# Kernel optimization log

Hardware: AMD Instinct MI355X
Metric: run time of the kernel (lower is better)

The kernel has to match this reference:

```python
"""Interleaved hybrid decoder trunk: 2 layers, each = pre-RMSNorm token mixer + pre-RMSNorm memory cross-attention + pre-RMSNorm squared-ReLU MLP, with plain residual adds and a final RMSNorm.

Layer i uses token mixer (i mod 2): mixer 0 = chunked causal gMLP spatial gating (16 head groups, 128x128 lower-triangular position mixing per group inside 128-token chunks); mixer 1 = S5-style complex-diagonal state-space layer (128 channel groups of 16, each driving a 64-dim complex diagonal state, ZOH discretisation, associative scan over positions) followed by a GLU.

Inputs: x (BATCH, SEQ, D_MODEL), mem (BATCH, 256, D_MODEL), plus parameters.
Output: (BATCH, SEQ, D_MODEL).
"""
import math
import jax, jax.numpy as jnp
from jax import lax

D_MODEL = 2048
BATCH = 2
SEQ = 4096
DEPTH = 2

N_MIXERS = 2
MEM_LEN = 256
CHUNK = 128
A_HEAD_DIM = 128
A_WIDTH = D_MODEL
A_HEADS = A_WIDTH // A_HEAD_DIM
B_GROUP = 16
B_STATE = 64
B_WIDTH = D_MODEL
B_GROUPS = B_WIDTH // B_GROUP
DT_MIN = 1e-3
DT_MAX = 1e-1
LAM_RE_MAX = -1e-4
X_HEADS = 4
X_HEAD_DIM = D_MODEL // X_HEADS
D_FF = 4 * D_MODEL
EPS = 1e-6


F32 = jnp.float32


def rms_norm(x, g):
    xf = x.astype(F32)
    y = xf * lax.rsqrt(jnp.mean(xf * xf, axis=-1, keepdims=True) + EPS)
    return (y * g.astype(F32)).astype(x.dtype)


def layer_norm(x, g, b):
    xf = x.astype(F32)
    mu = jnp.mean(xf, axis=-1, keepdims=True)
    var = jnp.mean(jnp.square(xf - mu), axis=-1, keepdims=True)
    y = (xf - mu) * lax.rsqrt(var + EPS)
    return (y * g.astype(F32) + b.astype(F32)).astype(x.dtype)


def chunked_gmlp(h, w_in, b_in, ln_g, ln_b, w_s, b_s, w_out):
    bsz, seq, _ = h.shape
    z = jax.nn.gelu(h @ w_in + b_in, approximate=False)
    u, v = jnp.split(z, 2, axis=-1)
    v = layer_norm(v, ln_g, ln_b)
    v = v.reshape(bsz, seq // CHUNK, CHUNK, A_HEADS, A_HEAD_DIM)
    causal = jnp.tril(jnp.ones((CHUNK, CHUNK), dtype=bool))
    w = jnp.where(causal[None], w_s, jnp.zeros((), w_s.dtype))
    s = jnp.einsum('hts,bnshd->bnthd', w, v) + jnp.swapaxes(b_s, 0, 1)[None, None, :, :, None]
    s = s.reshape(bsz, seq, A_WIDTH)
    return (u * s) @ w_out


def s5_glu(h, w_in, lam_re, lam_im, log_dt, bm_re, bm_im, cm_re, cm_im, d_skip, w_out, b_out):
    bsz, seq, _ = h.shape
    u = (h @ w_in).astype(F32).reshape(bsz, seq, B_GROUPS, B_GROUP)
    lam = lax.complex(jnp.minimum(lam_re.astype(F32), LAM_RE_MAX), lam_im.astype(F32))
    dt = jnp.exp(log_dt.astype(F32))[:, None]
    lam_bar = jnp.exp(lam * dt)
    bmat = lax.complex(bm_re.astype(F32), bm_im.astype(F32))
    b_bar = ((lam_bar - 1.0) / lam)[..., None] * bmat
    bu = jnp.einsum('gpc,bsgc->sbgp', b_bar, u.astype(jnp.complex64))
    a = jnp.broadcast_to(lam_bar[None, None], (seq, 1, B_GROUPS, B_STATE))

    def combine(left, right):
        a_l, b_l = left
        a_r, b_r = right
        return a_r * a_l, a_r * b_l + b_r

    _, states = lax.associative_scan(combine, (a, bu), axis=0)
    cmat = lax.complex(cm_re.astype(F32), cm_im.astype(F32))
    y = jnp.einsum('gcp,sbgp->bsgc', cmat, states).real + d_skip.astype(F32) * u
    y = jax.nn.gelu(y.reshape(bsz, seq, B_WIDTH), approximate=False).astype(h.dtype)
    val, gate = jnp.split(y @ w_out + b_out, 2, axis=-1)
    return val * jax.nn.sigmoid(gate)


def memory_attention(h, mem_n, w_q, w_kv, w_o):
    bsz, seq, _ = h.shape
    m = mem_n.shape[1]
    q = (h @ w_q).reshape(bsz, seq, X_HEADS, X_HEAD_DIM)
    k, v = jnp.split(mem_n @ w_kv, 2, axis=-1)
    k = k.reshape(bsz, m, X_HEADS, X_HEAD_DIM)
    v = v.reshape(bsz, m, X_HEADS, X_HEAD_DIM)
    scores = jnp.einsum('bshd,bmhd->bhsm', q, k).astype(F32) * (X_HEAD_DIM ** -0.5)
    p = jax.nn.softmax(scores, axis=-1).astype(v.dtype)
    o = jnp.einsum('bhsm,bmhd->bshd', p, v).reshape(bsz, seq, X_HEADS * X_HEAD_DIM)
    return o @ w_o


def squared_relu_mlp(h, w_up, w_down):
    return jnp.square(jax.nn.relu(h @ w_up)) @ w_down


def setup_inputs(seed: int = 0) -> dict:
    key = jax.random.key(seed)
    ks = iter(jax.random.split(key, 64))

    def nrm(shape, scale):
        return scale * jax.random.normal(next(ks), shape, F32)

    n_a = len(range(0, DEPTH, N_MIXERS))
    n_b = len(range(1, DEPTH, N_MIXERS))
    x = nrm((BATCH, SEQ, D_MODEL), 1.0)
    mem = nrm((BATCH, MEM_LEN, D_MODEL), 1.0)
    g_mix = 1.0 + nrm((DEPTH, D_MODEL), 0.02)
    g_xattn = 1.0 + nrm((DEPTH, D_MODEL), 0.02)
    g_mem = 1.0 + nrm((DEPTH, D_MODEL), 0.02)
    g_ff = 1.0 + nrm((DEPTH, D_MODEL), 0.02)
    g_final = 1.0 + nrm((D_MODEL,), 0.02)
    a_w_in = nrm((n_a, D_MODEL, 2 * A_WIDTH), D_MODEL ** -0.5)
    a_b_in = nrm((n_a, 2 * A_WIDTH), 0.02)
    a_ln_g = 1.0 + nrm((n_a, A_WIDTH), 0.02)
    a_ln_b = nrm((n_a, A_WIDTH), 0.02)
    a_w_s = nrm((n_a, A_HEADS, CHUNK, CHUNK), 0.5 * CHUNK ** -0.5)
    a_b_s = 1.0 + nrm((n_a, A_HEADS, CHUNK), 0.1)
    a_w_out = nrm((n_a, A_WIDTH, D_MODEL), A_WIDTH ** -0.5)
    b_w_in = nrm((n_b, D_MODEL, B_WIDTH), D_MODEL ** -0.5)
    n_idx = jnp.arange(B_STATE, dtype=F32)
    b_lam_re = -0.5 + nrm((n_b, B_GROUPS, B_STATE), 0.01)
    b_lam_im = math.pi * n_idx + nrm((n_b, B_GROUPS, B_STATE), 0.01)
    b_log_dt = jax.random.uniform(next(ks), (n_b, B_GROUPS), F32, math.log(DT_MIN), math.log(DT_MAX))
    b_bm_re = nrm((n_b, B_GROUPS, B_STATE, B_GROUP), (2 * B_GROUP) ** -0.5)
    b_bm_im = nrm((n_b, B_GROUPS, B_STATE, B_GROUP), (2 * B_GROUP) ** -0.5)
    b_cm_re = nrm((n_b, B_GROUPS, B_GROUP, B_STATE), B_STATE ** -0.5)
    b_cm_im = nrm((n_b, B_GROUPS, B_GROUP, B_STATE), B_STATE ** -0.5)
    b_d = nrm((n_b, B_GROUPS, B_GROUP), 1.0)
    b_w_out = nrm((n_b, B_WIDTH, 2 * D_MODEL), B_WIDTH ** -0.5)
    b_b_out = nrm((n_b, 2 * D_MODEL), 0.02)
    x_w_q = nrm((DEPTH, D_MODEL, D_MODEL), D_MODEL ** -0.5)
    x_w_kv = nrm((DEPTH, D_MODEL, 2 * D_MODEL), D_MODEL ** -0.5)
    x_w_o = nrm((DEPTH, D_MODEL, D_MODEL), D_MODEL ** -0.5)
    f_w_up = nrm((DEPTH, D_MODEL, D_FF), D_MODEL ** -0.5)
    f_w_down = nrm((DEPTH, D_FF, D_MODEL), D_FF ** -0.5)
    return {
        'x': x, 'mem': mem,
        'g_mix': g_mix, 'g_xattn': g_xattn, 'g_mem': g_mem, 'g_ff': g_ff, 'g_final': g_final,
        'a_w_in': a_w_in, 'a_b_in': a_b_in, 'a_ln_g': a_ln_g, 'a_ln_b': a_ln_b,
        'a_w_s': a_w_s, 'a_b_s': a_b_s, 'a_w_out': a_w_out,
        'b_w_in': b_w_in, 'b_lam_re': b_lam_re, 'b_lam_im': b_lam_im, 'b_log_dt': b_log_dt,
        'b_bm_re': b_bm_re, 'b_bm_im': b_bm_im, 'b_cm_re': b_cm_re, 'b_cm_im': b_cm_im,
        'b_d': b_d, 'b_w_out': b_w_out, 'b_b_out': b_b_out,
        'x_w_q': x_w_q, 'x_w_kv': x_w_kv, 'x_w_o': x_w_o,
        'f_w_up': f_w_up, 'f_w_down': f_w_down,
    }


def reference(x, mem, g_mix, g_xattn, g_mem, g_ff, g_final,
              a_w_in, a_b_in, a_ln_g, a_ln_b, a_w_s, a_b_s, a_w_out,
              b_w_in, b_lam_re, b_lam_im, b_log_dt, b_bm_re, b_bm_im, b_cm_re, b_cm_im,
              b_d, b_w_out, b_b_out,
              x_w_q, x_w_kv, x_w_o, f_w_up, f_w_down):
    for i in range(DEPTH):
        j = i // N_MIXERS
        h = rms_norm(x, g_mix[i])
        if i % N_MIXERS == 0:
            x = x + chunked_gmlp(h, a_w_in[j], a_b_in[j], a_ln_g[j], a_ln_b[j],
                                 a_w_s[j], a_b_s[j], a_w_out[j])
        else:
            x = x + s5_glu(h, b_w_in[j], b_lam_re[j], b_lam_im[j], b_log_dt[j],
                           b_bm_re[j], b_bm_im[j], b_cm_re[j], b_cm_im[j],
                           b_d[j], b_w_out[j], b_b_out[j])
        x = x + memory_attention(rms_norm(x, g_xattn[i]), rms_norm(mem, g_mem[i]),
                                 x_w_q[i], x_w_kv[i], x_w_o[i])
        x = x + squared_relu_mlp(rms_norm(x, g_ff[i]), f_w_up[i], f_w_down[i])
    return rms_norm(x, g_final)
```

## Files before the change

### kernel.hip

```cpp
#include <hip/hip_runtime.h>
#include <hip/hip_cooperative_groups.h>
#include <cstdio>
#include <cstdint>
namespace cg = cooperative_groups;
#define MK_N_LAUNCHES 1
namespace pg8 {
#define PG8_LAS __attribute__((address_space(3)))
typedef unsigned short bf16_t;
typedef short bf16x8 __attribute__((ext_vector_type(8)));
typedef float f32x4 __attribute__((ext_vector_type(4)));
typedef unsigned u32x4 __attribute__((ext_vector_type(4)));
constexpr int BM = 256, BK = 64, HALF = 128, HTB = HALF * BK * 2  , STAGE_BYTES = 8 * HTB, NXCD = 8, WGM = 8;

__host__ __device__ __forceinline__ int lds_byte(int r, int c) { const int st = (r >> 4) * 2 + (c >> 5), rr = r & 15, cc = c & 31, ob = rr * 64 + cc * 2; return st * 1024 + (ob ^ (((ob >> 9) & 1) << 5)); }
__host__ __device__ __forceinline__ void stage_rc(int b, int& R, int& C) { const int st = b / 1024, sb = b % 1024, swz = sb ^ (((sb >> 9) & 1) << 5); R = (st >> 1) * 16 + swz / 64; C = (st & 1) * 32 + (swz % 64) / 2; }
__host__ __device__ __forceinline__ int perm32(int rho) { const int n = rho >> 4, i = rho & 15; return 8 * (i >> 2) + 4 * n + (i & 3); }

struct Unit { int pm, pn; };
struct Gemm { const bf16_t* A; const bf16_t* Bt; int M, N, K; };

struct StaticOrder {
    int nM, nN, nwg, G, c;
    __host__ __device__ void init(int M, int N, int G_, int c_) { nM = M / BM; nN = N / BM; nwg = nM * nN; G = G_; c = c_; }
    __host__ __device__ bool next(int i, Unit& u) const {
        const long L = (long)i * G + c; if (L >= nwg) return false;
        int wgid = (int)L; { const int q = nwg / NXCD, r = nwg % NXCD, xcd = wgid % NXCD, off = wgid / NXCD; wgid = (xcd < r ? xcd * (q + 1) : r * (q + 1) + (xcd - r) * q) + off; }
        const int nig = WGM * nN, gid = wgid / nig, fm = gid * WGM, gsz = (nM - fm) < WGM ? (nM - fm) : WGM;
        u.pm = fm + ((wgid % nig) % gsz); u.pn = (wgid % nig) / gsz; return true;
    }
    __device__ __forceinline__ void a_ready(const Unit&) const {}
    __device__ __forceinline__ void done(const Unit&) const {}
};

__device__ __forceinline__ unsigned cvt_pk_bf16(float lo, float hi) { unsigned r; asm volatile("v_cvt_pk_bf16_f32 %0, %1, %2" : "=v"(r) : "v"(lo), "v"(hi)); return r; }
typedef float f32x2 __attribute__((ext_vector_type(2)));
__device__ __forceinline__ f32x2 gelu_pk(f32x2 v) {
    const f32x2 av = __builtin_elementwise_abs(v), d = av * 0.2316418882f + 1.0f;
    f32x2 t; t.x = __builtin_amdgcn_rcpf(d.x); t.y = __builtin_amdgcn_rcpf(d.y);
// ... 189 lines not shown
            const char* a2 = last ? nA : cA + (size_t)(t + 2) * kstep; const char* b2 = last ? nB : cB + (size_t)(t + 2) * kstep;
            const char* a3 = a2 + kstep; const char* b3 = b2 + kstep;
            if (last && has_next) S.a_ready(nxt);
            if constexpr (SP2) {
            PG8_LDB(B0, 0, 0); PG8_LDB(B1, 0, 1); PG8_SCHED; PG8_LDA(At, 0, 0); PG8_STAGE(PG8_SA(1, 1), a1 + hstep, voffA);
            PG8_WAIT_V(8); PG8_WAIT_L(0); PG8_BAR; PG8_MMA(0, 0, At, B0); PG8_MMA(0, 1, At, B1); PG8_BAR; PG8_SCHED;
            PG8_LDA(At, 0, 1); PG8_STAGE(PG8_SB(0, 0), b2, voffB); PG8_STAGE(PG8_SB(0, 1), b2 + hstep, voffB); PG8_STAGE(PG8_SA(0, 0), a2, voffA);
            PG8_WAIT_V(8); PG8_WAIT_L(0); PG8_BAR; PG8_MMA(1, 0, At, B0); PG8_MMA(1, 1, At, B1); PG8_BAR; PG8_SCHED;
            PG8_LDB(B0, 1, 0); PG8_LDB(B1, 1, 1); PG8_SCHED; PG8_LDA(At, 1, 0); PG8_STAGE(PG8_SA(0, 1), a2 + hstep, voffA);
            PG8_WAIT_V(8); PG8_WAIT_L(0); PG8_BAR; PG8_MMA(0, 0, At, B0); PG8_MMA(0, 1, At, B1); PG8_BAR; PG8_SCHED;
            PG8_LDA(At, 1, 1); PG8_STAGE(PG8_SB(1, 0), b3, voffB); PG8_STAGE(PG8_SB(1, 1), b3 + hstep, voffB); PG8_STAGE(PG8_SA(1, 0), a3, voffA);
            PG8_WAIT_V(8); PG8_WAIT_L(0); PG8_BAR; PG8_MMA(1, 0, At, B0); PG8_MMA(1, 1, At, B1); PG8_BAR; PG8_SCHED;
            } else {
            PG8_LDB(B0, 0, 0); PG8_SCHED; PG8_LDA(At, 0, 0); PG8_STAGE(PG8_SA(1, 1), a1 + hstep, voffA);
            PG8_WAIT_L(8); PG8_BAR; PG8_WAIT_L(0); PG8_MMA(0, 0, At, B0); PG8_BAR; PG8_SCHED;
            PG8_LDB(B1, 0, 1); PG8_STAGE(PG8_SB(0, 0), b2, voffB);
            PG8_BAR; PG8_WAIT_L(0); PG8_MMA(0, 1, At, B1); PG8_BAR;
            PG8_LDA(At, 0, 1); PG8_STAGE(PG8_SA(0, 0), a2, voffA);
            PG8_BAR; PG8_WAIT_L(0); PG8_MMA(1, 0, At, B0); PG8_BAR; PG8_SCHED;
            PG8_STAGE(PG8_SB(0, 1), b2 + hstep, voffB);
            PG8_WAIT_V(6); PG8_BAR; PG8_MMA(1, 1, At, B1); PG8_BAR;
            PG8_LDB(B0, 1, 0); PG8_SCHED; PG8_LDA(At, 1, 0); PG8_STAGE(PG8_SA(0, 1), a2 + hstep, voffA);
            PG8_WAIT_L(8); PG8_BAR; PG8_WAIT_L(0); PG8_MMA(0, 0, At, B0); PG8_BAR; PG8_SCHED;
            PG8_LDB(B1, 1, 1); PG8_STAGE(PG8_SB(1, 0), b3, voffB);
            PG8_BAR; PG8_WAIT_L(0); PG8_MMA(0, 1, At, B1); PG8_BAR;
            PG8_LDA(At, 1, 1); PG8_STAGE(PG8_SA(1, 0), a3, voffA);
            PG8_BAR; PG8_WAIT_L(0); PG8_MMA(1, 0, At, B0); PG8_BAR; PG8_SCHED;
            PG8_STAGE(PG8_SB(1, 1), b3 + hstep, voffB);
            PG8_WAIT_V(6); PG8_BAR; PG8_MMA(1, 1, At, B1); PG8_BAR;
            }
        }
        if constexpr (ALIGN_EPI) { if (wr == 0) PG8_BAR; }
        if constexpr (!Epi::AFTER_DRAIN) { Unit ue = cur; asm volatile("" : "+s"(ue.pm), "+s"(ue.pn));
            E(acc, ue, wr, wc, fr, fq); S.done(cur); }
        if (!has_next) break;
#pragma unroll
        for (int a = 0; a < 2; ++a)
#pragma unroll
            for (int b = 0; b < 2; ++b)
#pragma unroll
                for (int m = 0; m < 4; ++m)
#pragma unroll
                    for (int n = 0; n < 2; ++n) acc[a][b][m][n] = (f32x4){0.f, 0.f, 0.f, 0.f};
        cur = nxt; cA = nA; cB = nB; ++ui;
        if constexpr (ALIGN_EPI) { if (wr == 1) PG8_BAR; }
    }
    PG8_WAIT_V(0);
    if constexpr (!ALIGN_EPI) { if (wr == 0) PG8_BAR; }
    PG8_BAR;
    if constexpr (Epi::AFTER_DRAIN) { E.fused(acc, cur, wr, wc, fr, fq, lds, wid, lane); S.done(cur); }
#undef PG8_SA
#undef PG8_SB
#undef PG8_STAGE
#undef PG8_LDA
#undef PG8_LDB
#undef PG8_MMA
#undef PG8_WAIT_V
#undef PG8_WAIT_L
#undef PG8_BAR
#undef PG8_SCHED
}
}
#ifndef MK_N_LAUNCHES
#define MK_N_LAUNCHES 1
#endif
constexpr int BATCH = 2, SEQ = 4096, D = 2048, M = BATCH * SEQ, MEMLEN = 256, MROWS = BATCH * MEMLEN, FF = 8192;
constexpr int NWAVES = 8, NTHREADS = 512, NPH = 20;
// ... 1 lines not shown
constexpr size_t MiB = 1u << 20;
constexpr size_t WS_W_AIN = 2 * MiB, WS_W_AOUT = 18 * MiB, WS_W_BIN = 26 * MiB, WS_W_BOUT = 34 * MiB, WS_W_Q = 50 * MiB, WS_W_KV = 66 * MiB, WS_W_O = 98 * MiB, WS_W_UP = 114 * MiB, WS_W_DN = 178 * MiB;
constexpr size_t WS_XB = 242 * MiB, WS_MEMB = 274 * MiB, WS_KB = 276 * MiB, WS_VB = 280 * MiB, WS_VTB = 284 * MiB, WS_SSQ = 288 * MiB, WS_VST = 290 * MiB, WS_SSQM = 292 * MiB, WS_S5ST = 294 * MiB;
constexpr size_t WS_R = 304 * MiB, WS_END = 432 * MiB;
#define GAS __attribute__((address_space(1)))
#define LAS __attribute__((address_space(3)))
typedef unsigned short bf16;
typedef unsigned v4u __attribute__((ext_vector_type(4)));
typedef unsigned v2u __attribute__((ext_vector_type(2)));
typedef float f32x4 __attribute__((ext_vector_type(4)));
typedef float f32x2 __attribute__((ext_vector_type(2)));
typedef short bf16x8 __attribute__((ext_vector_type(8)));
#define LDS_WAIT() asm volatile("s_waitcnt lgkmcnt(0)" ::: "memory")
__device__ __forceinline__ unsigned f2bf(float f) { unsigned u = __builtin_bit_cast(unsigned, f); return (u + 0x7fffu + ((u >> 16) & 1u)) >> 16; }
__device__ __forceinline__ unsigned pk2(float lo, float hi) { return f2bf(lo) | (f2bf(hi) << 16); }
__device__ __forceinline__ float bflo(unsigned w) { return __builtin_bit_cast(float, w << 16); }
__device__ __forceinline__ float bfhi(unsigned w) { return __builtin_bit_cast(float, w & 0xffff0000u); }
__device__ __forceinline__ float wave_sum(float v) {
#pragma unroll
    for (int o = 1; o < 64; o <<= 1) v += __shfl_xor(v, o);
    return v;
}
__device__ __forceinline__ float wave_max(float v) {
#pragma unroll
    for (int o = 1; o < 64; o <<= 1) v = fmaxf(v, __shfl_xor(v, o));
    return v;
}
__device__ __forceinline__ float gelu_exact(float v) { return 0.5f * v * (1.0f + erff(v * 0.70710678118654752f)); }

struct Args { const float* in[30]; float* out; unsigned char* ws; int ph_lo, ph_hi; };
__device__ __forceinline__ const float* ka_in(int i) { const __attribute__((address_space(4))) char* ka = (const __attribute__((address_space(4))) char*)__builtin_amdgcn_kernarg_segment_ptr(); asm volatile("" : "+s"(ka)); return *(const float* const __attribute__((address_space(4)))*)(ka + 8 * i); }

__device__ __forceinline__ int glu_rowmap(int n) { return n < 2048 ? 32 * (n >> 4) + (n & 15) : 32 * ((n - 2048) >> 4) + 16 + (n & 15); }
__device__ __forceinline__ void conv_item(const float* W, int K, int N, const float* gk, int mode, bf16* WT, LAS float* scr, int item, int lane) {
    const int nblk = N >> 6, kb = item / nblk, nb = item - kb * nblk, k0 = 64 * kb, n0 = 64 * nb;
    f32x4 v[16];
#pragma unroll
    for (int i = 0; i < 16; ++i) { const int kk = 4 * i + (lane >> 4); v[i] = *(const f32x4*)(W + (size_t)(k0 + kk) * N + n0 + 4 * (lane & 15)); }
#pragma unroll
    for (int i = 0; i < 16; ++i) { const int kk = 4 * i + (lane >> 4); const float s = gk ? gk[k0 + kk] : 1.0f; LAS float* d = scr + kk * 65 + 4 * (lane & 15);
        d[0] = v[i][0] * s; d[1] = v[i][1] * s; d[2] = v[i][2] * s; d[3] = v[i][3] * s; }
    LDS_WAIT();
    const int c = lane & 7;
#pragma unroll
    for (int j = 0; j < 8; ++j) { const int n = (lane >> 3) + 8 * j; const LAS float* s = scr + (8 * c) * 65 + n;
        v4u o; o.x = pk2(s[0 * 65], s[1 * 65]); o.y = pk2(s[2 * 65], s[3 * 65]); o.z = pk2(s[4 * 65], s[5 * 65]); o.w = pk2(s[6 * 65], s[7 * 65]);
        const int nr = mode ? glu_rowmap(n0 + n) : (n0 + n);
        *(v4u*)(WT + (size_t)nr * K + k0 + 8 * c) = o; }
    LDS_WAIT();
}
__device__ __forceinline__ void row_to_bf16(const float* xrow, bf16* orow, float* ssqrow, int lane) {
    f32x4 v[8]; float s = 0.f;
#pragma unroll
    for (int j = 0; j < 8; ++j) { v[j] = ((const f32x4*)xrow)[lane + 64 * j]; s += (v[j][0] * v[j][0] + v[j][1] * v[j][1]) + (v[j][2] * v[j][2] + v[j][3] * v[j][3]); }
    s = wave_sum(s);
#pragma unroll
    for (int j = 0; j < 8; ++j) { v2u w; w.x = pk2(v[j][0], v[j][1]); w.y = pk2(v[j][2], v[j][3]); ((v2u*)orow)[lane + 64 * j] = w; }
    if (lane < 32) ssqrow[lane] = (lane == 0) ? s : 0.f;
}
__device__ __forceinline__ void p0_prologue(unsigned char* ws, LAS unsigned char* lds, int wave, int lane) {
    LAS float* scr = (LAS float*)(lds + wave * 16640);
    const int gw = blockIdx.x * NWAVES + wave, NGW = gridDim.x * NWAVES;
    constexpr int NITEMS = 30720;
    for (int it0 = gw; it0 < NITEMS; it0 += NGW) {
        int r = __builtin_amdgcn_readfirstlane(it0);
        const float* W; const float* g = nullptr; bf16* WT; int K = 2048, N = 2048, mode = 0;
        if (r < 2048) { W = ka_in(7); g = ka_in(2); WT = (bf16*)(ws + WS_W_AIN); N = 4096; }
        else if ((r -= 2048) < 1024) { W = ka_in(13); WT = (bf16*)(ws + WS_W_AOUT); }
        else if ((r -= 1024) < 1024) { W = ka_in(14); g = ka_in(2) + 2048; WT = (bf16*)(ws + WS_W_BIN); }
        else if ((r -= 1024) < 2048) { W = ka_in(23); WT = (bf16*)(ws + WS_W_BOUT); N = 4096; mode = 1; }
        else if ((r -= 2048) < 2048) { const int i = r >> 10; r &= 1023; W = ka_in(25) + (size_t)i * 2048 * 2048; g = ka_in(3) + i * 2048; WT = (bf16*)(ws + WS_W_Q + i * 8 * MiB); }
        else if ((r -= 2048) < 4096) { const int i = r >> 11; r &= 2047; W = ka_in(26) + (size_t)i * 2048 * 4096; g = ka_in(4) + i * 2048; WT = (bf16*)(ws + WS_W_KV + i * 16 * MiB); N = 4096; }
        else if ((r -= 4096) < 2048) { const int i = r >> 10; r &= 1023; W = ka_in(27) + (size_t)i * 2048 * 2048; WT = (bf16*)(ws + WS_W_O + i * 8 * MiB); }
        else if ((r -= 2048) < 8192) { const int i = r >> 12; r &= 4095; W = ka_in(28) + (size_t)i * 2048 * 8192; g = ka_in(5) + i * 2048; WT = (bf16*)(ws + WS_W_UP + i * 32 * MiB); N = 8192; }
        else { r -= 8192; const int i = r >> 12; r &= 4095; W = ka_in(29) + (size_t)i * 8192 * 2048; WT = (bf16*)(ws + WS_W_DN + i * 32 * MiB); K = 8192; }
        conv_item(W, K, N, g, mode, WT, scr, r, lane);
    }
    for (int m = gw; m < M + MROWS; m += NGW) {
        if (m < M) row_to_bf16(ka_in(0) + (size_t)m * D, (bf16*)(ws + WS_XB) + (size_t)m * D, (float*)(ws + WS_SSQ) + (size_t)m * 64, lane);
        else { const int r = m - M; row_to_bf16(ka_in(1) + (size_t)r * D, (bf16*)(ws + WS_MEMB) + (size_t)r * D, (float*)(ws + WS_SSQM) + (size_t)r * 64, lane); }
    }
}
__device__ __forceinline__ void final_norm(float* x, const float* g, int wave, int lane) {
    const int gw = blockIdx.x * NWAVES + wave, NGW = gridDim.x * NWAVES;
    for (int m = gw; m < M; m += NGW) { f32x4* xr = (f32x4*)(x + (size_t)m * D); f32x4 v[8]; float s = 0.f;
#pragma unroll
        for (int j = 0; j < 8; ++j) { v[j] = xr[lane + 64 * j]; s += (v[j][0] * v[j][0] + v[j][1] * v[j][1]) + (v[j][2] * v[j][2] + v[j][3] * v[j][3]); }
        const float rs = 1.0f / sqrtf(wave_sum(s) * (1.0f / D) + 1e-6f);
#pragma unroll
        for (int j = 0; j < 8; ++j) { const f32x4 gv = ((const f32x4*)g)[lane + 64 * j]; xr[lane + 64 * j] = v[j] * rs * gv; } }
}
__device__ __forceinline__ void gating_simple(LAS unsigned char* lds, const bf16* z, const float* vst, const float* ln_g, const float* ln_b, const float* w_s, const float* b_s, bf16* gbuf, int tid) {
    LAS float* vln = (LAS float*)lds;
    LAS float* Wl = (LAS float*)(lds + 65536);
    LAS float* mu = (LAS float*)(lds + 65536 + 128 * 129 * 4);
    LAS float* rsd = mu + 128;
    for (int unit = blockIdx.x; unit < 1024; unit += gridDim.x) {
        const int h = unit & 15, tok0 = (unit >> 4) * 128;
        if (tid < 128) { const float* p = vst + (size_t)(tok0 + tid) * 64; float s1 = 0.f, s2 = 0.f;
#pragma unroll 8
            for (int i = 0; i < 32; ++i) { s1 += p[2 * i]; s2 += p[2 * i + 1]; }
            const float mean = s1 * (1.0f / 2048.0f), var = s2 * (1.0f / 2048.0f) - mean * mean; mu[tid] = mean; rsd[tid] = 1.0f / sqrtf(var + 1e-6f); }
        __syncthreads();
        { const int s = tid >> 2, db = (tid & 3) * 32; const float mean = mu[s], rs = rsd[s];
            const bf16* vp = z + (size_t)(tok0 + s) * 4096 + 2048 + h * 128 + db;
#pragma unroll
            for (int q = 0; q < 4; ++q) { const v4u w = *(const v4u*)(vp + 8 * q); const float* gp = ln_g + h * 128 + db + 8 * q; const float* bp = ln_b + h * 128 + db + 8 * q; LAS float* o = vln + s * 128 + db + 8 * q;
                o[0] = (bflo(w.x) - mean) * rs * gp[0] + bp[0]; o[1] = (bfhi(w.x) - mean) * rs * gp[1] + bp[1]; o[2] = (bflo(w.y) - mean) * rs * gp[2] + bp[2]; o[3] = (bfhi(w.y) - mean) * rs * gp[3] + bp[3];
                o[4] = (bflo(w.z) - mean) * rs * gp[4] + bp[4]; o[5] = (bfhi(w.z) - mean) * rs * gp[5] + bp[5]; o[6] = (bflo(w.w) - mean) * rs * gp[6] + bp[6]; o[7] = (bfhi(w.w) - mean) * rs * gp[7] + bp[7]; }
            const float* wp = w_s + ((size_t)h * 128 + s) * 128 + db;
#pragma unroll
            for (int q = 0; q < 8; ++q) { const f32x4 w4 = *(const f32x4*)(wp + 4 * q); LAS float* o = Wl + s * 129 + db + 4 * q; o[0] = w4[0]; o[1] = w4[1]; o[2] = w4[2]; o[3] = w4[3]; } }
        __syncthreads();
        { const int t = tid >> 2, d0 = (tid & 3) * 32, tmax = t | 15; float acc[32];
// ... 333 lines not shown
#pragma unroll
                for (int ks = 0; ks < 8; ++ks) { if (2 * ks <= t1 || 2 * ks <= t0) {
                    const int s = 2 * ks + (fq >> 1);
                    const bf16x8 bfr = *(const LAS bf16x8*)(UI + (((s * 64 + 16 * nf + fr) * 2 + (fq & 1)) * 16));
                    if (2 * ks <= t0) { bf16x8 tf = (bf16x8){0, 0, 0, 0, 0, 0, 0, 0}; if (s <= t0) tf = *(const LAS bf16x8*)(KST + ((t0 - s) * 16 + fr) * 16 + 8 * (fq & 1)); acc0 = __builtin_amdgcn_mfma_f32_16x16x32_bf16(tf, bfr, acc0, 0, 0, 0); }
                    if (2 * ks <= t1) { bf16x8 tf = (bf16x8){0, 0, 0, 0, 0, 0, 0, 0}; if (s <= t1) tf = *(const LAS bf16x8*)(KST + ((t1 - s) * 16 + fr) * 16 + 8 * (fq & 1)); acc1 = __builtin_amdgcn_mfma_f32_16x16x32_bf16(tf, bfr, acc1, 0, 0, 0); } } }
#pragma unroll
                for (int ks = 0; ks < 4; ++ks) { const bf16x8 xf = *(const LAS bf16x8*)(XP + (16 * nf + fr) * 136 + 32 * ks + 8 * fq);
                    acc0 = __builtin_amdgcn_mfma_f32_16x16x32_bf16(CM[0][ks], xf, acc0, 0, 0, 0); acc1 = __builtin_amdgcn_mfma_f32_16x16x32_bf16(CM[1][ks], xf, acc1, 0, 0, 0); }
#pragma unroll
                for (int ti = 0; ti < 2; ++ti) { const int t = ti ? t1 : t0; const f32x4 a = ti ? acc1 : acc0; const int n = 16 * nf + fr;
                    const v2u uw = *(const LAS v2u*)(UI + (((t * 64 + n) * 2 + (fq >> 1)) * 16) + 8 * (fq & 1));
                    const pg8::f32x2 g0 = pg8::gelu_pk((pg8::f32x2){a[0] + dsk[0] * bflo(uw.x), a[1] + dsk[1] * bfhi(uw.x)}), g1 = pg8::gelu_pk((pg8::f32x2){a[2] + dsk[2] * bflo(uw.y), a[3] + dsk[3] * bfhi(uw.y)});
                    v2u ow; ow.x = pg8::cvt_pk_bf16(g0.x, g0.y); ow.y = pg8::cvt_pk_bf16(g1.x, g1.y);
                    *(v2u*)(yb + (size_t)(b * SEQ + q * 1024 + 16 * n + t) * 2048 + 16 * g + 4 * fq) = ow; } }
        }
    }
    __syncthreads();
}
#ifndef EN
#define EN(k) 1
#endif
template <int PH> __device__ __forceinline__ void run_phase(unsigned char* ws, float* X, LAS unsigned char* lds, int wave, int lane) {
    const int G = gridDim.x, bx = blockIdx.x;
    bf16* XB = (bf16*)(ws + WS_XB); float* SSQ = (float*)(ws + WS_SSQ);
    bf16* R0 = (bf16*)(ws + WS_R);
    constexpr int layer = (PH >= 10) ? 1 : 0;
    if constexpr (!EN(PH)) { return; }
    else if constexpr (PH == 0) p0_prologue(ws, lds, wave, lane);
    else if constexpr (PH == 1) {
        if (bx < 64) { const int i = bx >> 5;
            pg8::Gemm g{(const pg8::bf16_t*)(ws + WS_MEMB), (const pg8::bf16_t*)(ws + WS_W_KV + (size_t)i * 16 * MiB), MROWS, 4096, 2048}; pg8::StaticOrder S; S.init(MROWS, 4096, 32, bx & 31);
            pg8::EpiKV E{(pg8::bf16_t*)(ws + WS_KB + (size_t)i * 2 * MiB), (pg8::bf16_t*)(ws + WS_VB + (size_t)i * 2 * MiB), (pg8::bf16_t*)(ws + WS_VTB + (size_t)i * 2 * MiB), (const float*)(ws + WS_SSQM)};
            pg8::gemm_phase<pg8::EpiKV, pg8::StaticOrder, true, true>(lds, g, S, E, wave, lane); }
    } else if constexpr (PH == 2) {
        pg8::Gemm g{XB, (const pg8::bf16_t*)(ws + WS_W_AIN), M, 4096, 2048}; pg8::StaticOrder S; S.init(M, 4096, G, bx);
        pg8::EpiAct<1, true> E{R0, 4096, ka_in(8), SSQ, 32, 1.0f, (float*)(ws + WS_VST), 8};
        pg8::gemm_phase<pg8::EpiAct<1, true>, pg8::StaticOrder, true, true>(lds, g, S, E, wave, lane);
    } else if constexpr (PH == 3) {
#if defined(GATING_SIMPLE)
        gating_simple(lds, R0, (const float*)(ws + WS_VST), ka_in(9), ka_in(10), ka_in(11), ka_in(12), R0 + (size_t)M * 4096, wave * 64 + lane);
#else
        gating_mfma(lds, R0, (const float*)(ws + WS_VST), ka_in(9), ka_in(10), ka_in(11), ka_in(12), R0 + (size_t)M * 4096, wave, lane);
#endif
    }
    else if constexpr (PH == 4 || PH == 7 || PH == 9 || PH == 16 || PH == 18) {
        const pg8::bf16_t* A; const pg8::bf16_t* W; int K = 2048; const float* base = X;
        if constexpr (PH == 4) { A = R0 + (size_t)M * 4096; W = (const pg8::bf16_t*)(ws + WS_W_AOUT); base = ka_in(0); }
        else if constexpr (PH == 7 || PH == 16) { A = R0 + (size_t)M * 2048; W = (const pg8::bf16_t*)(ws + WS_W_O + (size_t)layer * 8 * MiB); }
        else { A = R0; W = (const pg8::bf16_t*)(ws + WS_W_DN + (size_t)layer * 32 * MiB); K = 8192; }
        pg8::Gemm g{A, W, M, 2048, K}; pg8::StaticOrder S; S.init(M, 2048, G, bx);
        pg8::EpiRes E{base, X, XB, SSQ};
        pg8::gemm_phase<pg8::EpiRes, pg8::StaticOrder, true, true>(lds, g, S, E, wave, lane);
    } else if constexpr (PH == 5 || PH == 14 || PH == 10) {
        const pg8::bf16_t* W = (PH == 10) ? (const pg8::bf16_t*)(ws + WS_W_BIN) : (const pg8::bf16_t*)(ws + WS_W_Q + (size_t)layer * 8 * MiB);
        pg8::Gemm g{XB, W, M, 2048, 2048}; pg8::StaticOrder S; S.init(M, 2048, G, bx);
        pg8::EpiAct<0, false> E{R0, 2048, nullptr, SSQ, (PH == 14) ? 64 : 32, (PH == 10) ? 1.0f : 0.044194173824159216f * 1.4426950408889634f, nullptr, 0};
        pg8::gemm_phase<pg8::EpiAct<0, false>, pg8::StaticOrder, true, true>(lds, g, S, E, wave, lane);
    } else if constexpr (PH == 6 || PH == 15) {
#if defined(ATTN_SIMPLE)
        attn_simple(lds, R0, (const bf16*)(ws + WS_KB + (size_t)layer * 2 * MiB), (const bf16*)(ws + WS_VB + (size_t)layer * 2 * MiB), R0 + (size_t)M * 2048, wave, lane);
#else
        attn_mfma(lds, R0, (const bf16*)(ws + WS_KB + (size_t)layer * 2 * MiB), (const bf16*)(ws + WS_VTB + (size_t)layer * 2 * MiB), R0 + (size_t)M * 2048, wave, lane);
#endif
    }
    else if constexpr (PH == 8 || PH == 17) {
        pg8::Gemm g{XB, (const pg8::bf16_t*)(ws + WS_W_UP + (size_t)layer * 32 * MiB), M, FF, 2048}; pg8::StaticOrder S; S.init(M, FF, G, bx);
        pg8::EpiAct<2, false> E{R0, FF, nullptr, SSQ, 32, 1.0f, nullptr, 0};
        pg8::gemm_phase<pg8::EpiAct<2, false>, pg8::StaticOrder, true, true>(lds, g, S, E, wave, lane);
    } else if constexpr (PH == 11) {
#if defined(S5_SIMPLE)
        s5_pass_a(R0, (f32x2*)(ws + WS_S5ST), wave, lane);
#endif
    } else if constexpr (PH == 12) {
#if defined(S5_SIMPLE)
        s5_pass_c(lds, R0, (const f32x2*)(ws + WS_S5ST), R0 + (size_t)M * 2048, wave, lane);
#else
        s5_mfma(lds, R0, R0 + (size_t)M * 2048, wave, lane);
#endif
    }
    else if constexpr (PH == 13) {
        pg8::Gemm g{R0 + (size_t)M * 2048, (const pg8::bf16_t*)(ws + WS_W_BOUT), M, 4096, 2048}; pg8::StaticOrder S; S.init(M, 4096, G, bx);
        pg8::EpiGlu E{X, X, XB, SSQ, ka_in(24)};
        pg8::gemm_phase<pg8::EpiGlu, pg8::StaticOrder, true, true>(lds, g, S, E, wave, lane);
    } else if constexpr (PH == 19) final_norm(X, ka_in(6), wave, lane);
}
__device__ __forceinline__ int lane_id() { int l; asm volatile("v_mbcnt_lo_u32_b32 %0, -1, 0\n\tv_mbcnt_hi_u32_b32 %0, -1, %0" : "=v"(l)); return l; }

#define XB_TMO      128
#define XB_XCNT(j)  (256  + 64 * (j))
#define XB_XSUB(j)  (1280 + 64 * (j))
#define XB_XGEN(j)  (2304 + 64 * (j))
#define XB_TOP      3328
#define XB_TOPGEN   3392
#define XCD_BAR_WORDS 3456
#define XB_SPIN_CAP (1u << 22)
__device__ __forceinline__ unsigned xb_ld(unsigned* p)              { return __hip_atomic_load(p, __ATOMIC_RELAXED, __HIP_MEMORY_SCOPE_AGENT); }
__device__ __forceinline__ unsigned xb_add(unsigned* p, unsigned v) { return __hip_atomic_fetch_add(p, v, __ATOMIC_RELAXED, __HIP_MEMORY_SCOPE_AGENT); }
__device__ __forceinline__ unsigned xb_xcc_id() { return (unsigned)__builtin_amdgcn_s_getreg((3 << 11) | 20) & 0xFu; }
#define XB_SPIN(cond, bar) do { unsigned _sp = 0; while (cond) { __builtin_amdgcn_s_sleep(1); \
    if ((++_sp & 255u) == 0u) { if (xb_ld(&(bar)[XB_TMO])) break; if (_sp > XB_SPIN_CAP) { atomicAdd(&(bar)[XB_TMO], 1u); break; } } } } while (0)
__device__ __forceinline__ void xcd_barrier_complete(unsigned* bar, unsigned x, unsigned& nloc, unsigned& nx) {
    const unsigned G = gridDim.x * gridDim.y * gridDim.z;
    unsigned sum, cnt, mine, sp = 0u;
    for (;;) {
        sum = 0u; cnt = 0u; mine = 0u;
#pragma unroll
        for (unsigned j = 0; j < 16; ++j) { const unsigned c = xb_ld(&bar[XB_XCNT(j)]); sum += c; cnt += (c > 0u) ? 1u : 0u; mine = (j == x) ? c : mine; }
        if (sum == G) break;
        __builtin_amdgcn_s_sleep(1);
        if ((++sp & 255u) == 0u) { if (xb_ld(&bar[XB_TMO])) break; if (sp > XB_SPIN_CAP) { atomicAdd(&bar[XB_TMO], 1u); break; } }
    }
    nloc = mine > 0u ? mine : 1u; nx = cnt > 0u ? cnt : 1u;
}
__device__ __forceinline__ void xcd_barrier(unsigned* bar, volatile LAS unsigned* st, bool is_t0) {
    asm volatile("s_waitcnt vmcnt(0)" ::: "memory");
    __syncthreads();
// ... 9 lines not shown
            asm volatile("s_waitcnt vmcnt(0)" ::: "memory");
            const unsigned og = xb_add(&bar[XB_TOP], 1u);
            const unsigned tg = og / nx;
            if (og + 1u == (tg + 1u) * nx) xb_add(&bar[XB_TOPGEN], 1u);
            else XB_SPIN(xb_ld(&bar[XB_TOPGEN]) == tg, bar);
            __builtin_amdgcn_fence(__ATOMIC_ACQUIRE, "agent");
            xb_add(&bar[XB_XGEN(x)], 1u);
            asm volatile("s_waitcnt vmcnt(0)" ::: "memory");
        } else {
            XB_SPIN(xb_ld(&bar[XB_XGEN(x)]) == gen, bar);
            __builtin_amdgcn_fence(__ATOMIC_ACQUIRE, "agent");
            asm volatile("s_waitcnt vmcnt(0)" ::: "memory");
        }
    }
    __syncthreads();
}

__global__ void __launch_bounds__(NTHREADS, 2) trunk_fwd(Args args) {
    extern __shared__ __attribute__((aligned(16))) unsigned char lds_raw[];
    LAS unsigned char* lds = (LAS unsigned char*)lds_raw;
    const int wave = __builtin_amdgcn_readfirstlane((int)threadIdx.x >> 6);
    const int lo = args.ph_lo, hi = args.ph_hi;
    unsigned* bar = (unsigned*)args.ws + 4096;
    volatile LAS unsigned* st = (volatile LAS unsigned*)(lds + LDS_BYTES - 64);
#if MK_N_LAUNCHES == 1
    { const int l0 = lane_id(); if (wave == 0 && l0 < 2) st[l0] = 0u; __syncthreads(); if (wave == 0 && l0 == 0) (void)xb_add(&bar[XB_XCNT(xb_xcc_id())], 1u); }
#define GRID_BAR(k) do { if ((k) == 1) cg::this_grid().sync(); else xcd_barrier(bar, st, wave == 0 && lane_id() == 0); } while (0)
#else
#define GRID_BAR(k) do { } while (0)
#endif
#ifndef DUP_PH
#define DUP_PH -1
#endif
#define PHASE(k) if (lo <= (k) && (k) < hi) { if ((k) > lo) GRID_BAR(k); run_phase<k>(args.ws, args.out, lds, wave, lane_id()); if ((k) == DUP_PH) { GRID_BAR(2); run_phase<k>(args.ws, args.out, lds, wave, lane_id()); } }
    PHASE(0) PHASE(1) PHASE(2) PHASE(3) PHASE(4) PHASE(5) PHASE(6) PHASE(7) PHASE(8) PHASE(9)
    PHASE(10)
#if defined(S5_SIMPLE)
    PHASE(11)
#endif
    PHASE(12) PHASE(13) PHASE(14) PHASE(15) PHASE(16) PHASE(17) PHASE(18) PHASE(19)
#undef PHASE
}

extern "C" void kernel_launch(void* const* d_in, const int* in_sizes, int n_in, void* d_out, int out_size, void* d_ws, size_t ws_size, hipStream_t stream) {
    static int grid = 0;
    if (grid == 0) {
        if (n_in != 30 || out_size != M * D || ws_size < WS_END) { fprintf(stderr, "kernel_launch: unexpected shapes (n_in %d out %d ws %zu)\n", n_in, out_size, ws_size); grid = -1; return; }
        int dev = 0, cus = 0, per_cu = 0;
        if (hipGetDevice(&dev) != hipSuccess || hipDeviceGetAttribute(&cus, hipDeviceAttributeMultiprocessorCount, dev) != hipSuccess) { grid = -1; return; }
        if (hipFuncSetAttribute((const void*)trunk_fwd, hipFuncAttributeMaxDynamicSharedMemorySize, LDS_BYTES) != hipSuccess) { fprintf(stderr, "kernel_launch: hipFuncSetAttribute failed\n"); grid = -1; return; }
        if (hipOccupancyMaxActiveBlocksPerMultiprocessor(&per_cu, (const void*)trunk_fwd, NTHREADS, LDS_BYTES) != hipSuccess || per_cu < 1) { fprintf(stderr, "kernel_launch: occupancy query says %d\n", per_cu); grid = -1; return; }
        grid = cus;
    }
    if (grid < 0) return;
    if (hipMemsetAsync(d_ws, 0, 65536, stream) != hipSuccess) { fprintf(stderr, "kernel_launch: memset failed\n"); return; }
    Args a{};
    for (int i = 0; i < 30; ++i) a.in[i] = (const float*)d_in[i];
    a.out = (float*)d_out; a.ws = (unsigned char*)d_ws;
#if MK_N_LAUNCHES == 1
    a.ph_lo = 0; a.ph_hi = NPH;
    void* kargs[] = {&a};
    hipError_t e = hipLaunchCooperativeKernel((const void*)trunk_fwd, dim3(grid), dim3(NTHREADS), kargs, LDS_BYTES, stream);
    if (e != hipSuccess) fprintf(stderr, "kernel_launch: cooperative launch failed: %s\n", hipGetErrorString(e));
#else
    for (int ph = 0; ph < NPH; ++ph) { a.ph_lo = ph; a.ph_hi = ph + 1; hipLaunchKernelGGL(trunk_fwd, dim3(grid), dim3(NTHREADS), LDS_BYTES, stream, a); }
#endif
}
```

Baseline: 2.057 ms.

## Split weight conversion across phases and double-buffer conversion loads

The fp32-to-bf16 weight transpose/convert work is split so only the first-layer weights are converted in the prologue. The remaining items are converted in phase 1, alongside the memory KV GEMM, by blocks not used for it. Each wave's conversion loop now double-buffers global loads, fetching the next tile while finishing the current one. This shortens the serial prologue and hides load latency, at the cost of more registers and a hard-coded split point. A disabled GEMM probe path and an asm register barrier in the epilogue are also added.

```diff
diff --git a/kernel.hip b/kernel.hip
--- a/kernel.hip
+++ b/kernel.hip
@@ -4,6 +4,7 @@
 #include <cstdint>
 namespace cg = cooperative_groups;
 #define MK_N_LAUNCHES 1
+#define PG8_SP2V true
 namespace pg8 {
 #define PG8_LAS __attribute__((address_space(3)))
 typedef unsigned short bf16_t;
@@ -259,7 +260,7 @@
         }
         if constexpr (ALIGN_EPI) { if (wr == 0) PG8_BAR; }
         if constexpr (!Epi::AFTER_DRAIN) { Unit ue = cur; asm volatile("" : "+s"(ue.pm), "+s"(ue.pn));
-            E(acc, ue, wr, wc, fr, fq); S.done(cur); }
+            int fre = fr, fqe = fq; asm volatile("" : "+v"(fre), "+v"(fqe)); E(acc, ue, wr, wc, fre, fqe); S.done(cur); }
         if (!has_next) break;
 #pragma unroll
         for (int a = 0; a < 2; ++a)
@@ -327,22 +328,54 @@
 __device__ __forceinline__ const float* ka_in(int i) { const __attribute__((address_space(4))) char* ka = (const __attribute__((address_space(4))) char*)__builtin_amdgcn_kernarg_segment_ptr(); asm volatile("" : "+s"(ka)); return *(const float* const __attribute__((address_space(4)))*)(ka + 8 * i); }
 
 __device__ __forceinline__ int glu_rowmap(int n) { return n < 2048 ? 32 * (n >> 4) + (n & 15) : 32 * ((n - 2048) >> 4) + 16 + (n & 15); }
-__device__ __forceinline__ void conv_item(const float* W, int K, int N, const float* gk, int mode, bf16* WT, LAS float* scr, int item, int lane) {
-    const int nblk = N >> 6, kb = item / nblk, nb = item - kb * nblk, k0 = 64 * kb, n0 = 64 * nb;
-    f32x4 v[16];
-#pragma unroll
-    for (int i = 0; i < 16; ++i) { const int kk = 4 * i + (lane >> 4); v[i] = *(const f32x4*)(W + (size_t)(k0 + kk) * N + n0 + 4 * (lane & 15)); }
-#pragma unroll
-    for (int i = 0; i < 16; ++i) { const int kk = 4 * i + (lane >> 4); const float s = gk ? gk[k0 + kk] : 1.0f; LAS float* d = scr + kk * 65 + 4 * (lane & 15);
-        d[0] = v[i][0] * s; d[1] = v[i][1] * s; d[2] = v[i][2] * s; d[3] = v[i][3] * s; }
+struct ConvSel { const float* W; const float* g; bf16* WT; int K, N, mode, item; };
+__device__ __forceinline__ ConvSel conv_select(unsigned char* ws, int r) {
+    ConvSel s; s.g = nullptr; s.K = 2048; s.N = 2048; s.mode = 0;
+    if (r < 2048) { s.W = ka_in(7); s.g = ka_in(2); s.WT = (bf16*)(ws + WS_W_AIN); s.N = 4096; }
+    else if ((r -= 2048) < 1024) { s.W = ka_in(13); s.WT = (bf16*)(ws + WS_W_AOUT); }
+    else if ((r -= 1024) < 1024) { s.W = ka_in(14); s.g = ka_in(2) + 2048; s.WT = (bf16*)(ws + WS_W_BIN); }
+    else if ((r -= 1024) < 2048) { s.W = ka_in(23); s.WT = (bf16*)(ws + WS_W_BOUT); s.N = 4096; s.mode = 1; }
+    else if ((r -= 2048) < 2048) { const int i = r >> 10; r &= 1023; s.W = ka_in(25) + (size_t)i * 2048 * 2048; s.g = ka_in(3) + i * 2048; s.WT = (bf16*)(ws + WS_W_Q + i * 8 * MiB); }
+    else if ((r -= 2048) < 4096) { const int i = r >> 11; r &= 2047; s.W = ka_in(26) + (size_t)i * 2048 * 4096; s.g = ka_in(4) + i * 2048; s.WT = (bf16*)(ws + WS_W_KV + i * 16 * MiB); s.N = 4096; }
+    else if ((r -= 4096) < 2048) { const int i = r >> 10; r &= 1023; s.W = ka_in(27) + (size_t)i * 2048 * 2048; s.WT = (bf16*)(ws + WS_W_O + i * 8 * MiB); }
+    else if ((r -= 2048) < 8192) { const int i = r >> 12; r &= 4095; s.W = ka_in(28) + (size_t)i * 2048 * 8192; s.g = ka_in(5) + i * 2048; s.WT = (bf16*)(ws + WS_W_UP + i * 32 * MiB); s.N = 8192; }
+    else { r -= 8192; const int i = r >> 12; r &= 4095; s.W = ka_in(29) + (size_t)i * 8192 * 2048; s.WT = (bf16*)(ws + WS_W_DN + i * 32 * MiB); s.K = 8192; }
+    s.item = r; return s;
+}
+__device__ __forceinline__ void conv_load(const ConvSel& s, f32x4 (&v)[16], int lane) {
+    const int nblk = s.N >> 6, kb = s.item / nblk, nb = s.item - kb * nblk, k0 = 64 * kb, n0 = 64 * nb;
+#pragma unroll
+    for (int i = 0; i < 16; ++i) { const int kk = 4 * i + (lane >> 4); v[i] = *(const f32x4*)(s.W + (size_t)(k0 + kk) * s.N + n0 + 4 * (lane & 15)); }
+}
+__device__ __forceinline__ void conv_finish(const ConvSel& s, const f32x4 (&v)[16], LAS float* scr, int lane) {
+    const int nblk = s.N >> 6, kb = s.item / nblk, nb = s.item - kb * nblk, k0 = 64 * kb, n0 = 64 * nb;
+#pragma unroll
+    for (int i = 0; i < 16; ++i) { const int kk = 4 * i + (lane >> 4); const float sc = s.g ? s.g[k0 + kk] : 1.0f; LAS float* d = scr + kk * 65 + 4 * (lane & 15);
+        d[0] = v[i][0] * sc; d[1] = v[i][1] * sc; d[2] = v[i][2] * sc; d[3] = v[i][3] * sc; }
     LDS_WAIT();
     const int c = lane & 7;
 #pragma unroll
-    for (int j = 0; j < 8; ++j) { const int n = (lane >> 3) + 8 * j; const LAS float* s = scr + (8 * c) * 65 + n;
-        v4u o; o.x = pk2(s[0 * 65], s[1 * 65]); o.y = pk2(s[2 * 65], s[3 * 65]); o.z = pk2(s[4 * 65], s[5 * 65]); o.w = pk2(s[6 * 65], s[7 * 65]);
-        const int nr = mode ? glu_rowmap(n0 + n) : (n0 + n);
-        *(v4u*)(WT + (size_t)nr * K + k0 + 8 * c) = o; }
+    for (int j = 0; j < 8; ++j) { const int n = (lane >> 3) + 8 * j; const LAS float* sp = scr + (8 * c) * 65 + n;
+        v4u o; o.x = pk2(sp[0 * 65], sp[1 * 65]); o.y = pk2(sp[2 * 65], sp[3 * 65]); o.z = pk2(sp[4 * 65], sp[5 * 65]); o.w = pk2(sp[6 * 65], sp[7 * 65]);
+        const int nr = s.mode ? glu_rowmap(n0 + n) : (n0 + n);
+        *(v4u*)(s.WT + (size_t)nr * s.K + k0 + 8 * c) = o; }
     LDS_WAIT();
+}
+template <int PART> __device__ __forceinline__ int conv_index(int j) { return PART == 0 ? 8192 + j : (j < 8192 ? j : j + 4096); }
+template <int PART> __device__ __forceinline__ void conv_run(unsigned char* ws, LAS float* scr, int first, int step, int limit, int lane) {
+    if (first >= limit) return;
+    f32x4 va[16], vb[16];
+    ConvSel sa = conv_select(ws, conv_index<PART>(__builtin_amdgcn_readfirstlane(first))), sb = sa;
+    conv_load(sa, va, lane);
+    for (int j = first; j < limit; j += 2 * step) {
+        const bool hb = (j + step) < limit;
+        if (hb) { sb = conv_select(ws, conv_index<PART>(__builtin_amdgcn_readfirstlane(j + step))); conv_load(sb, vb, lane); }
+        conv_finish(sa, va, scr, lane);
+        if (!hb) break;
+        const bool ha = (j + 2 * step) < limit;
+        if (ha) { sa = conv_select(ws, conv_index<PART>(__builtin_amdgcn_readfirstlane(j + 2 * step))); conv_load(sa, va, lane); }
+        conv_finish(sb, vb, scr, lane);
+    }
 }
 __device__ __forceinline__ void row_to_bf16(const float* xrow, bf16* orow, float* ssqrow, int lane) {
     f32x4 v[8]; float s = 0.f;
@@ -356,25 +389,19 @@
 __device__ __forceinline__ void p0_prologue(unsigned char* ws, LAS unsigned char* lds, int wave, int lane) {
     LAS float* scr = (LAS float*)(lds + wave * 16640);
     const int gw = blockIdx.x * NWAVES + wave, NGW = gridDim.x * NWAVES;
-    constexpr int NITEMS = 30720;
-    for (int it0 = gw; it0 < NITEMS; it0 += NGW) {
-        int r = __builtin_amdgcn_readfirstlane(it0);
-        const float* W; const float* g = nullptr; bf16* WT; int K = 2048, N = 2048, mode = 0;
-        if (r < 2048) { W = ka_in(7); g = ka_in(2); WT = (bf16*)(ws + WS_W_AIN); N = 4096; }
-        else if ((r -= 2048) < 1024) { W = ka_in(13); WT = (bf16*)(ws + WS_W_AOUT); }
-        else if ((r -= 1024) < 1024) { W = ka_in(14); g = ka_in(2) + 2048; WT = (bf16*)(ws + WS_W_BIN); }
-        else if ((r -= 1024) < 2048) { W = ka_in(23); WT = (bf16*)(ws + WS_W_BOUT); N = 4096; mode = 1; }
-        else if ((r -= 2048) < 2048) { const int i = r >> 10; r &= 1023; W = ka_in(25) + (size_t)i * 2048 * 2048; g = ka_in(3) + i * 2048; WT = (bf16*)(ws + WS_W_Q + i * 8 * MiB); }
-        else if ((r -= 2048) < 4096) { const int i = r >> 11; r &= 2047; W = ka_in(26) + (size_t)i * 2048 * 4096; g = ka_in(4) + i * 2048; WT = (bf16*)(ws + WS_W_KV + i * 16 * MiB); N = 4096; }
-        else if ((r -= 4096) < 2048) { const int i = r >> 10; r &= 1023; W = ka_in(27) + (size_t)i * 2048 * 2048; WT = (bf16*)(ws + WS_W_O + i * 8 * MiB); }
-        else if ((r -= 2048) < 8192) { const int i = r >> 12; r &= 4095; W = ka_in(28) + (size_t)i * 2048 * 8192; g = ka_in(5) + i * 2048; WT = (bf16*)(ws + WS_W_UP + i * 32 * MiB); N = 8192; }
-        else { r -= 8192; const int i = r >> 12; r &= 4095; W = ka_in(29) + (size_t)i * 8192 * 2048; WT = (bf16*)(ws + WS_W_DN + i * 32 * MiB); K = 8192; }
-        conv_item(W, K, N, g, mode, WT, scr, r, lane);
-    }
+    conv_run<0>(ws, scr, gw, NGW, 4096, lane);
     for (int m = gw; m < M + MROWS; m += NGW) {
         if (m < M) row_to_bf16(ka_in(0) + (size_t)m * D, (bf16*)(ws + WS_XB) + (size_t)m * D, (float*)(ws + WS_SSQ) + (size_t)m * 64, lane);
         else { const int r = m - M; row_to_bf16(ka_in(1) + (size_t)r * D, (bf16*)(ws + WS_MEMB) + (size_t)r * D, (float*)(ws + WS_SSQM) + (size_t)r * 64, lane); }
     }
+}
+constexpr int CONV_REST = 26624, CONV_SPLIT = 22272;
+__device__ __forceinline__ void p1_convert(unsigned char* ws, LAS unsigned char* lds, int wave, int lane) {
+    LAS float* scr = (LAS float*)(lds + wave * 16640);
+    const int bx = blockIdx.x, G = gridDim.x;
+    if (G <= 64) { conv_run<1>(ws, scr, bx * NWAVES + wave, G * NWAVES, CONV_REST, lane); return; }
+    if (bx >= 64) conv_run<1>(ws, scr, (bx - 64) * NWAVES + wave, (G - 64) * NWAVES, CONV_SPLIT, lane);
+    else conv_run<1>(ws, scr, CONV_SPLIT + bx * NWAVES + wave, 64 * NWAVES, CONV_REST, lane);
 }
 __device__ __forceinline__ void final_norm(float* x, const float* g, int wave, int lane) {
     const int gw = blockIdx.x * NWAVES + wave, NGW = gridDim.x * NWAVES;
@@ -774,11 +801,12 @@
         if (bx < 64) { const int i = bx >> 5;
             pg8::Gemm g{(const pg8::bf16_t*)(ws + WS_MEMB), (const pg8::bf16_t*)(ws + WS_W_KV + (size_t)i * 16 * MiB), MROWS, 4096, 2048}; pg8::StaticOrder S; S.init(MROWS, 4096, 32, bx & 31);
             pg8::EpiKV E{(pg8::bf16_t*)(ws + WS_KB + (size_t)i * 2 * MiB), (pg8::bf16_t*)(ws + WS_VB + (size_t)i * 2 * MiB), (pg8::bf16_t*)(ws + WS_VTB + (size_t)i * 2 * MiB), (const float*)(ws + WS_SSQM)};
-            pg8::gemm_phase<pg8::EpiKV, pg8::StaticOrder, true, true>(lds, g, S, E, wave, lane); }
+            pg8::gemm_phase<pg8::EpiKV, pg8::StaticOrder, true, PG8_SP2V>(lds, g, S, E, wave, lane); }
+        p1_convert(ws, lds, wave, lane);
     } else if constexpr (PH == 2) {
         pg8::Gemm g{XB, (const pg8::bf16_t*)(ws + WS_W_AIN), M, 4096, 2048}; pg8::StaticOrder S; S.init(M, 4096, G, bx);
         pg8::EpiAct<1, true> E{R0, 4096, ka_in(8), SSQ, 32, 1.0f, (float*)(ws + WS_VST), 8};
-        pg8::gemm_phase<pg8::EpiAct<1, true>, pg8::StaticOrder, true, true>(lds, g, S, E, wave, lane);
+        pg8::gemm_phase<pg8::EpiAct<1, true>, pg8::StaticOrder, true, PG8_SP2V>(lds, g, S, E, wave, lane);
     } else if constexpr (PH == 3) {
 #if defined(GATING_SIMPLE)
         gating_simple(lds, R0, (const float*)(ws + WS_VST), ka_in(9), ka_in(10), ka_in(11), ka_in(12), R0 + (size_t)M * 4096, wave * 64 + lane);
@@ -793,12 +821,12 @@
         else { A = R0; W = (const pg8::bf16_t*)(ws + WS_W_DN + (size_t)layer * 32 * MiB); K = 8192; }
         pg8::Gemm g{A, W, M, 2048, K}; pg8::StaticOrder S; S.init(M, 2048, G, bx);
         pg8::EpiRes E{base, X, XB, SSQ};
-        pg8::gemm_phase<pg8::EpiRes, pg8::StaticOrder, true, true>(lds, g, S, E, wave, lane);
+        pg8::gemm_phase<pg8::EpiRes, pg8::StaticOrder, true, PG8_SP2V>(lds, g, S, E, wave, lane);
     } else if constexpr (PH == 5 || PH == 14 || PH == 10) {
         const pg8::bf16_t* W = (PH == 10) ? (const pg8::bf16_t*)(ws + WS_W_BIN) : (const pg8::bf16_t*)(ws + WS_W_Q + (size_t)layer * 8 * MiB);
         pg8::Gemm g{XB, W, M, 2048, 2048}; pg8::StaticOrder S; S.init(M, 2048, G, bx);
         pg8::EpiAct<0, false> E{R0, 2048, nullptr, SSQ, (PH == 14) ? 64 : 32, (PH == 10) ? 1.0f : 0.044194173824159216f * 1.4426950408889634f, nullptr, 0};
-        pg8::gemm_phase<pg8::EpiAct<0, false>, pg8::StaticOrder, true, true>(lds, g, S, E, wave, lane);
+        pg8::gemm_phase<pg8::EpiAct<0, false>, pg8::StaticOrder, true, PG8_SP2V>(lds, g, S, E, wave, lane);
     } else if constexpr (PH == 6 || PH == 15) {
 #if defined(ATTN_SIMPLE)
         attn_simple(lds, R0, (const bf16*)(ws + WS_KB + (size_t)layer * 2 * MiB), (const bf16*)(ws + WS_VB + (size_t)layer * 2 * MiB), R0 + (size_t)M * 2048, wave, lane);
@@ -809,7 +837,7 @@
     else if constexpr (PH == 8 || PH == 17) {
         pg8::Gemm g{XB, (const pg8::bf16_t*)(ws + WS_W_UP + (size_t)layer * 32 * MiB), M, FF, 2048}; pg8::StaticOrder S; S.init(M, FF, G, bx);
         pg8::EpiAct<2, false> E{R0, FF, nullptr, SSQ, 32, 1.0f, nullptr, 0};
-        pg8::gemm_phase<pg8::EpiAct<2, false>, pg8::StaticOrder, true, true>(lds, g, S, E, wave, lane);
+        pg8::gemm_phase<pg8::EpiAct<2, false>, pg8::StaticOrder, true, PG8_SP2V>(lds, g, S, E, wave, lane);
     } else if constexpr (PH == 11) {
 #if defined(S5_SIMPLE)
         s5_pass_a(R0, (f32x2*)(ws + WS_S5ST), wave, lane);
@@ -824,7 +852,7 @@
     else if constexpr (PH == 13) {
         pg8::Gemm g{R0 + (size_t)M * 2048, (const pg8::bf16_t*)(ws + WS_W_BOUT), M, 4096, 2048}; pg8::StaticOrder S; S.init(M, 4096, G, bx);
         pg8::EpiGlu E{X, X, XB, SSQ, ka_in(24)};
-        pg8::gemm_phase<pg8::EpiGlu, pg8::StaticOrder, true, true>(lds, g, S, E, wave, lane);
+        pg8::gemm_phase<pg8::EpiGlu, pg8::StaticOrder, true, PG8_SP2V>(lds, g, S, E, wave, lane);
     } else if constexpr (PH == 19) final_norm(X, ka_in(6), wave, lane);
 }
 __device__ __forceinline__ int lane_id() { int l; asm volatile("v_mbcnt_lo_u32_b32 %0, -1, 0\n\tv_mbcnt_hi_u32_b32 %0, -1, %0" : "=v"(l)); return l; }
@@ -900,8 +928,31 @@
 #ifndef DUP_PH
 #define DUP_PH -1
 #endif
+#if defined(PROBE_GEMM)
+#if PROBE_GEMM == 3
+typedef pg8::StaticOrder ProbeOrder;
+#else
+struct ProbeOrder { int c;
+    __device__ __forceinline__ void init(int, int, int, int c_) { c = c_; }
+    __device__ __forceinline__ bool next(int i, pg8::Unit& u) const { if (i >= 4) return false;
+#if PROBE_GEMM == 1
+        u.pm = 0; u.pn = 0;
+#else
+        u.pm = c >> 3; u.pn = c & 7;
+#endif
+        return true; }
+    __device__ __forceinline__ void a_ready(const pg8::Unit&) const {}
+    __device__ __forceinline__ void done(const pg8::Unit&) const {} };
+#endif
+#endif
 #define PHASE(k) if (lo <= (k) && (k) < hi) { if ((k) > lo) GRID_BAR(k); run_phase<k>(args.ws, args.out, lds, wave, lane_id()); if ((k) == DUP_PH) { GRID_BAR(2); run_phase<k>(args.ws, args.out, lds, wave, lane_id()); } }
     PHASE(0) PHASE(1) PHASE(2) PHASE(3) PHASE(4) PHASE(5) PHASE(6) PHASE(7) PHASE(8) PHASE(9)
+#if defined(PROBE_GEMM)
+    { GRID_BAR(2); const int lane = lane_id(); unsigned char* ws = args.ws; bf16* R0 = (bf16*)(ws + WS_R);
+      pg8::Gemm g{(bf16*)(ws + WS_XB), (const pg8::bf16_t*)(ws + WS_W_UP), M, FF, 2048}; ProbeOrder S; S.init(M, FF, gridDim.x, blockIdx.x);
+      pg8::EpiAct<2, false> E{R0, FF, nullptr, (float*)(ws + WS_SSQ), 32, 1.0f, nullptr, 0};
+      pg8::gemm_phase<pg8::EpiAct<2, false>, ProbeOrder, true, true>(lds, g, S, E, wave, lane); }
+#endif
     PHASE(10)
 #if defined(S5_SIMPLE)
     PHASE(11)
```

Measured after the change: 2.038 ms. About the same (-0.9%).
